# Kernel tuning notes

Measured on AMD Instinct MI355X. Metric: run time of the kernel, lower is better.

## Reference

```python
import math
import jax, jax.numpy as jnp
from jax import lax

D_MODEL = 2048
BATCH = 4
SEQ = 2048
DEPTH = 4

GDN_HEADS = 8
GDN_HEAD_DIM = 128
GDN_WIDTH = GDN_HEADS * GDN_HEAD_DIM
GDN_CONV = 4
GDN_CHUNK = 64
RWKV_HEAD_DIM = 64
RWKV_HEADS = 16
RWKV_WIDTH = RWKV_HEADS * RWKV_HEAD_DIM
RWKV_DECAY_LORA = 96
RWKV_ICLR_LORA = 96
RWKV_SHIFT_COLS = 3 * RWKV_WIDTH + RWKV_DECAY_LORA + RWKV_ICLR_LORA
RWKV_LN_EPS = 64e-5
S5_GROUP = 16
S5_WIDTH = 1024
S5_GROUPS = S5_WIDTH // S5_GROUP
S5_STATE = 64
N_BRANCH = 3
BRANCH_WIDTH = 1024
NORM_EPS = 1e-6

SPLIT_SIZES = (3 * GDN_WIDTH, GDN_WIDTH, GDN_HEADS, GDN_HEADS,
               RWKV_SHIFT_COLS, RWKV_WIDTH,
               S5_WIDTH, S5_WIDTH,
               N_BRANCH * D_MODEL)
IN_COLS = sum(SPLIT_SIZES)


def _split_cols(t, sizes):
    out, start = [], 0
    for s in sizes:
        out.append(t[..., start:start + s])
        start += s
    return out


def rms_norm(x, w, eps=NORM_EPS):
    xf = x.astype(jnp.float32)
    y = xf * lax.rsqrt(jnp.mean(xf * xf, axis=-1, keepdims=True) + eps)
    return (y * w.astype(jnp.float32)).astype(x.dtype)


def l2_normalize(x, eps=1e-6):
    return x * lax.rsqrt(jnp.sum(x * x, axis=-1, keepdims=True) + eps)


def causal_depthwise_conv(x, w):
    k_width, ch = w.shape
    return lax.conv_general_dilated(x, w[:, None, :].astype(x.dtype), window_strides=(1,),
                                    padding=[(k_width - 1, 0)],
                                    dimension_numbers=('NWC', 'WIO', 'NWC'),
                                    feature_group_count=ch)


def _to_chunks(t, n):
    bsz, _, h = t.shape[:3]
    t = t.reshape((bsz, n, GDN_CHUNK, h) + t.shape[3:])
    return t.transpose((1, 0, 3, 2) + tuple(range(4, t.ndim)))


def gated_delta_rule_chunked(q, k, v, beta, g):
    bsz, seq, h, dk = q.shape
    dv = v.shape[-1]
    n = seq // GDN_CHUNK
    q, k, v, beta, g = (_to_chunks(t, n) for t in (q, k, v, beta, g))
    g_cum = jnp.cumsum(g, axis=-1)
    idx = jnp.arange(GDN_CHUNK)
    strict = idx[:, None] > idx[None, :]
    incl = idx[:, None] >= idx[None, :]
    diff = g_cum[..., :, None] - g_cum[..., None, :]
    decay_strict = jnp.exp(jnp.where(strict, diff, -jnp.inf))
    decay_incl = jnp.exp(jnp.where(incl, diff, -jnp.inf))
    k_beta = k * beta[..., None]
    lower = jnp.einsum('nbhcd,nbhsd->nbhcs', k_beta, k) * decay_strict
    eye = jnp.eye(GDN_CHUNK, dtype=q.dtype)
    t_mat = lax.linalg.triangular_solve(eye + lower, jnp.broadcast_to(eye, lower.shape),
                                        left_side=True, lower=True)
    u = jnp.einsum('nbhcs,nbhse->nbhce', t_mat, v * beta[..., None])
    w = jnp.einsum('nbhcs,nbhsd->nbhcd', t_mat, k_beta * jnp.exp(g_cum)[..., None])
    attn = jnp.einsum('nbhcd,nbhsd->nbhcs', q, k) * decay_incl
    q_dec = q * jnp.exp(g_cum)[..., None]
    g_last = g_cum[..., -1]
    k_dec = k * jnp.exp(g_last[..., None] - g_cum)[..., None]

    def step(state, xs):
        q_i, k_i, u_i, w_i, a_i, gl_i = xs
        v_new = u_i - jnp.einsum('bhcd,bhde->bhce', w_i, state)
        o_i = (jnp.einsum('bhcd,bhde->bhce', q_i, state)
               + jnp.einsum('bhcs,bhse->bhce', a_i, v_new))
        state = state * jnp.exp(gl_i)[..., None, None] + jnp.einsum('bhcd,bhce->bhde', k_i, v_new)
        return state, o_i

    s0 = jnp.zeros((bsz, h, dk, dv), jnp.float32)
    _, o = lax.scan(step, s0, (q_dec, k_dec, u, w, attn, g_last))
    return o.transpose(1, 0, 3, 2, 4).reshape(bsz, seq, h, dv)


def gdn_branch(qkv, z, b_logit, a_logit, conv_w, a_log, dt_bias, norm_w):
    bsz, seq, _ = qkv.shape
    qkv = jax.nn.silu(causal_depthwise_conv(qkv, conv_w)).astype(jnp.float32)
    q, k, v = jnp.split(qkv, 3, axis=-1)
    hs = (bsz, seq, GDN_HEADS, GDN_HEAD_DIM)
    q = l2_normalize(q.reshape(hs)) * (GDN_HEAD_DIM ** -0.5)
    k = l2_normalize(k.reshape(hs))
    v = v.reshape(hs)
    beta = jax.nn.sigmoid(b_logit.astype(jnp.float32))
    g = -jnp.exp(a_log.astype(jnp.float32)) * jax.nn.softplus(
        a_logit.astype(jnp.float32) + dt_bias.astype(jnp.float32))
    o = gated_delta_rule_chunked(q, k, v, beta, g)
    o = rms_norm(o, norm_w) * jax.nn.silu(z.astype(jnp.float32).reshape(hs))
    return o.reshape(bsz, seq, GDN_WIDTH)


def rwkv7_scan(r, w, k, v, kk, a):
    bsz, seq, h, n = r.shape

    def step(state, xs):
        r_t, w_t, k_t, v_t, kk_t, a_t = xs
        sa = jnp.einsum('bhvk,bhk->bhv', state, -kk_t)
        state = (state * w_t[:, :, None, :] + sa[..., None] * (kk_t * a_t)[:, :, None, :]
                 + v_t[..., None] * k_t[:, :, None, :])
        return state, jnp.einsum('bhvk,bhk->bhv', state, r_t)

    xs = tuple(t.transpose(1, 0, 2, 3) for t in (r, w, k, v, kk, a))
    s0 = jnp.zeros((bsz, h, n, n), jnp.float32)
    _, y = lax.scan(step, s0, xs)
    return y.transpose(1, 0, 2, 3)


def rwkv7_branch(feat, z, mu, w0, w_up, a0, a_up, k_k, k_a, r_k, lnx_w, lnx_b):
    bsz, seq, _ = feat.shape
    f32 = jnp.float32
    feat = feat.astype(f32)
    prev = jnp.pad(feat[:, :-1], ((0, 0), (1, 0), (0, 0)))
    feat = feat + (prev - feat) * mu.astype(f32)
    r, k, v, wl, al = _split_cols(feat, (RWKV_WIDTH,) * 3 + (RWKV_DECAY_LORA, RWKV_ICLR_LORA))
    w_pre = w0.astype(f32) + jnp.tanh(wl) @ w_up.astype(f32)
    decay = jnp.exp(-jnp.exp(-jax.nn.softplus(-w_pre) - 0.5))
    a = jax.nn.sigmoid(a0.astype(f32) + al @ a_up.astype(f32))
    hs = (bsz, seq, RWKV_HEADS, RWKV_HEAD_DIM)
    kk = l2_normalize((k * k_k.astype(f32)).reshape(hs))
    k = k * (1.0 + (a - 1.0) * k_a.astype(f32))
    r, k, v, a, decay = (t.reshape(hs) for t in (r, k, v, a, decay))
    y = rwkv7_scan(r, decay, k, v, kk, a)
    mean = jnp.mean(y, axis=-1, keepdims=True)
    var = jnp.mean(jnp.square(y - mean), axis=-1, keepdims=True)
    y = ((y - mean) * lax.rsqrt(var + RWKV_LN_EPS) * lnx_w.astype(f32).reshape(RWKV_HEADS, RWKV_HEAD_DIM)
         + lnx_b.astype(f32).reshape(RWKV_HEADS, RWKV_HEAD_DIM))
    y = y + jnp.sum(r * k * r_k.astype(f32), axis=-1, keepdims=True) * v
    y = y * jax.nn.silu(z.astype(f32).reshape(hs))
    return y.reshape(bsz, seq, RWKV_WIDTH)


def s5_branch(u, z, a_re, a_im, log_dt, b_re, b_im, c_re, c_im, d_skip, glu_w, glu_b):
    bsz, seq, _ = u.shape
    f32 = jnp.float32
    u = u.astype(f32)
    ug = u.reshape(bsz, seq, S5_GROUPS, S5_GROUP)
    a_re, a_im, b_re, b_im, c_re, c_im = (t.astype(f32) for t in (a_re, a_im, b_re, b_im, c_re, c_im))
    dt = jnp.exp(log_dt.astype(f32))[:, None]
    mag = jnp.exp(a_re * dt)
    ab_re, ab_im = mag * jnp.cos(a_im * dt), mag * jnp.sin(a_im * dt)
    den = a_re * a_re + a_im * a_im
    coef_re = ((ab_re - 1.0) * a_re + ab_im * a_im) / den
    coef_im = (ab_im * a_re - (ab_re - 1.0) * a_im) / den
    bb_re = coef_re[..., None] * b_re - coef_im[..., None] * b_im
    bb_im = coef_re[..., None] * b_im + coef_im[..., None] * b_re
    bu_re = jnp.einsum('gpc,blgc->blgp', bb_re, ug)
    bu_im = jnp.einsum('gpc,blgc->blgp', bb_im, ug)
    shp = (1, seq, S5_GROUPS, S5_STATE)
    a_re_t = jnp.broadcast_to(ab_re, shp)
    a_im_t = jnp.broadcast_to(ab_im, shp)

    def combine(e1, e2):
        a1r, a1i, b1r, b1i = e1
        a2r, a2i, b2r, b2i = e2
        return (a1r * a2r - a1i * a2i, a1r * a2i + a1i * a2r,
                a2r * b1r - a2i * b1i + b2r, a2r * b1i + a2i * b1r + b2i)

    _, _, s_re, s_im = lax.associative_scan(combine, (a_re_t, a_im_t, bu_re, bu_im), axis=1)
    y = jnp.einsum('gcp,blgp->blgc', c_re, s_re) - jnp.einsum('gcp,blgp->blgc', c_im, s_im)
    y = y.reshape(bsz, seq, S5_WIDTH) + d_skip.astype(f32) * u
    y = jax.nn.gelu(y)
    y = y * jax.nn.sigmoid(y @ glu_w.astype(f32) + glu_b.astype(f32))
    return y * jax.nn.silu(z.astype(f32))


def setup_inputs(seed: int = 0) -> dict:
    key = jax.random.key(seed)
    ks = iter(jax.random.split(key, 40))
    f32 = jnp.float32

    def nrm(shape, s):
        return s * jax.random.normal(next(ks), shape, f32)

    def unif(shape, lo, hi):
        return jax.random.uniform(next(ks), shape, f32, lo, hi)

    gdn_dt = jnp.exp(unif((DEPTH, GDN_HEADS), math.log(1e-3), math.log(1e-1)))
    return {
        "x": nrm((BATCH, SEQ, D_MODEL), 1.0),
        "norm_w": 1.0 + nrm((DEPTH, D_MODEL), 0.02),
        "w_in": nrm((DEPTH, D_MODEL, IN_COLS), D_MODEL ** -0.5),
        "gdn_conv_w": nrm((DEPTH, GDN_CONV, 3 * GDN_WIDTH), GDN_CONV ** -0.5),
        "gdn_a_log": jnp.log(unif((DEPTH, GDN_HEADS), 1.0, 16.0)),
        "gdn_dt_bias": jnp.log(jnp.expm1(gdn_dt)),
        "gdn_norm_w": 1.0 + nrm((DEPTH, GDN_HEAD_DIM), 0.02),
        "rwkv_mu": unif((DEPTH, RWKV_SHIFT_COLS), 0.0, 1.0),
        "rwkv_w0": unif((DEPTH, RWKV_WIDTH), -6.5, -1.5),
        "rwkv_w_up": nrm((DEPTH, RWKV_DECAY_LORA, RWKV_WIDTH), 0.5 * RWKV_DECAY_LORA ** -0.5),
        "rwkv_a0": nrm((DEPTH, RWKV_WIDTH), 0.1),
        "rwkv_a_up": nrm((DEPTH, RWKV_ICLR_LORA, RWKV_WIDTH), 0.5 * RWKV_ICLR_LORA ** -0.5),
        "rwkv_k_k": 0.85 + nrm((DEPTH, RWKV_WIDTH), 0.05),
        "rwkv_k_a": 1.0 + nrm((DEPTH, RWKV_WIDTH), 0.05),
        "rwkv_r_k": nrm((DEPTH, RWKV_HEADS, RWKV_HEAD_DIM), 0.1),
        "rwkv_lnx_w": 1.0 + nrm((DEPTH, RWKV_WIDTH), 0.02),
        "rwkv_lnx_b": nrm((DEPTH, RWKV_WIDTH), 0.02),
        "s5_a_re": -0.5 + nrm((DEPTH, S5_GROUPS, S5_STATE), 0.01),
        "s5_a_im": jnp.pi * jnp.arange(S5_STATE, dtype=f32)[None, None, :] + nrm((DEPTH, S5_GROUPS, S5_STATE), 0.01),
        "s5_log_dt": unif((DEPTH, S5_GROUPS), math.log(1e-3), math.log(1e-1)),
        "s5_b_re": nrm((DEPTH, S5_GROUPS, S5_STATE, S5_GROUP), (2 * S5_GROUP) ** -0.5),
        "s5_b_im": nrm((DEPTH, S5_GROUPS, S5_STATE, S5_GROUP), (2 * S5_GROUP) ** -0.5),
        "s5_c_re": nrm((DEPTH, S5_GROUPS, S5_GROUP, S5_STATE), (2 * S5_STATE) ** -0.5),
        "s5_c_im": nrm((DEPTH, S5_GROUPS, S5_GROUP, S5_STATE), (2 * S5_STATE) ** -0.5),
        "s5_d": nrm((DEPTH, S5_WIDTH), 1.0),
        "s5_glu_w": nrm((DEPTH, S5_WIDTH, S5_WIDTH), S5_WIDTH ** -0.5),
        "s5_glu_b": nrm((DEPTH, S5_WIDTH), 0.02),
# ... rest of the reference not shown
```

## Files before the change

kernel.hip:

```cpp
#include <hip/hip_runtime.h>
#include <hip/hip_cooperative_groups.h>
#include <cstdio>
#include <cstdint>
namespace cg = cooperative_groups;
namespace pg8 {
#define PG8_LAS __attribute__((address_space(3)))
typedef unsigned short bf16_t;
typedef short bf16x8 __attribute__((ext_vector_type(8)));
typedef float f32x4 __attribute__((ext_vector_type(4)));
typedef unsigned u32x4 __attribute__((ext_vector_type(4)));
constexpr int BM = 256, BK = 64, HALF = 128, HTB = HALF * BK * 2  , STAGE_BYTES = 8 * HTB, NXCD = 8, WGM = 8;

__host__ __device__ __forceinline__ int lds_byte(int r, int c) { const int st = (r >> 4) * 2 + (c >> 5), rr = r & 15, cc = c & 31, ob = rr * 64 + cc * 2; return st * 1024 + (ob ^ (((ob >> 9) & 1) << 5)); }
__host__ __device__ __forceinline__ void stage_rc(int b, int& R, int& C) { const int st = b / 1024, sb = b % 1024, swz = sb ^ (((sb >> 9) & 1) << 5); R = (st >> 1) * 16 + swz / 64; C = (st & 1) * 32 + (swz % 64) / 2; }
__host__ __device__ __forceinline__ int perm32(int rho) { const int n = rho >> 4, i = rho & 15; return 8 * (i >> 2) + 4 * n + (i & 3); }

struct Unit { int pm, pn; };
struct Gemm { const bf16_t* A; const bf16_t* Bt; int M, N, K; };

struct StaticOrder {
    int nM, nN, nwg, G, c;
    __host__ __device__ void init(int M, int N, int G_, int c_) { nM = M / BM; nN = N / BM; nwg = nM * nN; G = G_; c = c_; }
    __host__ __device__ bool next(int i, Unit& u) const {
        const long L = (long)i * G + c; if (L >= nwg) return false;
// ... 126 lines not shown
            PG8_WAIT_L(8); PG8_BAR; PG8_WAIT_L(0); PG8_MMA(0, 0, At, B0); PG8_BAR; PG8_SCHED;
            PG8_LDB(B1, 1, 1); PG8_STAGE(PG8_SB(1, 0), b3, voffB);
            PG8_BAR; PG8_WAIT_L(0); PG8_MMA(0, 1, At, B1); PG8_BAR;
            PG8_LDA(At, 1, 1); PG8_STAGE(PG8_SA(1, 0), a3, voffA);
            PG8_BAR; PG8_WAIT_L(0); PG8_MMA(1, 0, At, B0); PG8_BAR; PG8_SCHED;
            PG8_STAGE(PG8_SB(1, 1), b3 + hstep, voffB);
            PG8_WAIT_V(6); PG8_BAR; PG8_MMA(1, 1, At, B1); PG8_BAR;
            }
        }
        if constexpr (ALIGN_EPI) { if (wr == 0) PG8_BAR; }
        if constexpr (!Epi::AFTER_DRAIN) { E(acc, cur, wr, wc, fr, fq); S.done(cur); }
        if (!has_next) break;
#pragma unroll
        for (int a = 0; a < 2; ++a)
#pragma unroll
            for (int b = 0; b < 2; ++b)
#pragma unroll
                for (int m = 0; m < 4; ++m)
#pragma unroll
                    for (int n = 0; n < 2; ++n) acc[a][b][m][n] = (f32x4){0.f, 0.f, 0.f, 0.f};
        cur = nxt; cA = nA; cB = nB; ++ui;
        if constexpr (ALIGN_EPI) { if (wr == 1) PG8_BAR; }
    }
    PG8_WAIT_V(0);
    if constexpr (!ALIGN_EPI) { if (wr == 0) PG8_BAR; }
    PG8_BAR;
    if constexpr (Epi::AFTER_DRAIN) { E.fused(acc, cur, wr, wc, fr, fq, lds, wid, lane); S.done(cur); }
#undef PG8_SA
#undef PG8_SB
#undef PG8_STAGE
#undef PG8_LDA
#undef PG8_LDB
#undef PG8_MMA
#undef PG8_WAIT_V
#undef PG8_WAIT_L
#undef PG8_BAR
#undef PG8_SCHED
}
}

#define GAS __attribute__((address_space(1)))
#define LAS __attribute__((address_space(3)))
typedef unsigned short bf16;
typedef unsigned u32x4 __attribute__((ext_vector_type(4)));
typedef unsigned u32x2 __attribute__((ext_vector_type(2)));
typedef float f32x4 __attribute__((ext_vector_type(4)));
typedef float f32x2 __attribute__((ext_vector_type(2)));

constexpr int NBATCH = 4, SEQ = 2048, TOK = NBATCH * SEQ, DM = 2048, DEPTH = 4;
constexpr int NIN = 16592, NINP = 16640;
constexpr int C_GQKV = 0, C_GZ = 3072, C_GB = 4096, C_GA = 4104, C_RF = 4112, C_RZ = 7376, C_SU = 8400, C_SZ = 9424, C_GATE = 10448;
constexpr int NWAVES = 8, NTHREADS = 512;
constexpr int LDS_BYTES = 147456;
constexpr int PH_PER_LAYER = 7, NPHASES = 1 + DEPTH * PH_PER_LAYER;

constexpr size_t MiB = 1u << 20;
constexpr size_t WS_WIN = 0, WS_WGLU = 260 * MiB, WS_WBR = 268 * MiB, WS_WOUT = 316 * MiB, WS_XN = 348 * MiB, WS_PROJ = 380 * MiB;
constexpr size_t WS_GQ = 640 * MiB, WS_GK = 672 * MiB, WS_GV = 704 * MiB, WS_GEG = 736 * MiB, WS_GBE = 737 * MiB, WS_GO = 738 * MiB;
constexpr size_t WS_RR = 770 * MiB, WS_RW = 802 * MiB, WS_RK = 834 * MiB, WS_RV = 866 * MiB, WS_RKK = 898 * MiB, WS_RKA = 930 * MiB, WS_RBON = 962 * MiB, WS_RY = 963 * MiB;
constexpr size_t WS_SY = 995 * MiB, WS_OBR = 1011 * MiB, WS_ACCF = 1059 * MiB, WS_MRG = 1123 * MiB, WS_CTL = 1155 * MiB, WS_END = 1156 * MiB;
constexpr size_t CTL_ZERO_BYTES = 65536;
constexpr int MISC_OFF = 147392;
static_assert((size_t)DEPTH * NINP * DM * 2 == 260 * MiB && (size_t)TOK * NINP * 2 == 260 * MiB, "ws map");

__device__ __forceinline__ unsigned f2bf(float f) { unsigned u = __builtin_bit_cast(unsigned, f); return (u + 0x7fffu + ((u >> 16) & 1u)) >> 16; }
__device__ __forceinline__ unsigned pk2(float lo, float hi) { return f2bf(lo) | (f2bf(hi) << 16); }
__device__ __forceinline__ float bflo(unsigned w) { return __builtin_bit_cast(float, w << 16); }
__device__ __forceinline__ float bfhi(unsigned w) { return __builtin_bit_cast(float, w & 0xffff0000u); }
__device__ __forceinline__ float bf1(bf16 h) { return __builtin_bit_cast(float, (unsigned)h << 16); }
__device__ __forceinline__ float sigmoidf_(float x) { return 1.f / (1.f + __expf(-x)); }
__device__ __forceinline__ float siluf_(float x) { return x / (1.f + __expf(-x)); }
__device__ __forceinline__ float softplusf_(float x) { return x > 20.f ? x : log1pf(expf(x)); }
__device__ __forceinline__ float gelu_tanh(float y) { const float t = 0.7978845608028654f * (y + 0.044715f * y * y * y); const float th = 1.f - 2.f / (1.f + __expf(2.f * t)); return 0.5f * y * (1.f + th); }
template <int CTRL> __device__ __forceinline__ float dppf(float v) { return __builtin_bit_cast(float, __builtin_amdgcn_update_dpp(0, __builtin_bit_cast(int, v), CTRL, 0xF, 0xF, true)); }
__device__ __forceinline__ float allred8(float v) { v += dppf<0xB1>(v); v += dppf<0x4E>(v); v += dppf<0x141>(v); return v; }
__device__ __forceinline__ float allred16(float v) { v = allred8(v); v += dppf<0x140>(v); return v; }
__device__ __forceinline__ float wave_sum(float v) {
#pragma unroll
    for (int o = 1; o < 64; o <<= 1) v += __shfl_xor(v, o);
    return v;
}
__device__ __forceinline__ void unpack8(const u32x4 w, float (&f)[8]) { f[0] = bflo(w.x); f[1] = bfhi(w.x); f[2] = bflo(w.y); f[3] = bfhi(w.y); f[4] = bflo(w.z); f[5] = bfhi(w.z); f[6] = bflo(w.w); f[7] = bfhi(w.w); }
__device__ __forceinline__ u32x4 pack8(const float (&f)[8]) { u32x4 w; w.x = pk2(f[0], f[1]); w.y = pk2(f[2], f[3]); w.z = pk2(f[4], f[5]); w.w = pk2(f[6], f[7]); return w; }

namespace pg8 {
struct EpiGlu {
    static constexpr bool PERM = true, AFTER_DRAIN = false;
    const bf16* Y1; const bf16* PROJ; const float* bias; bf16* O;
    __device__ __forceinline__ void operator()(const f32x4 (&acc)[2][2][4][2], const Unit& u, int wr, int wc, int fr, int fq) const {
        int row0 = u.pm * BM + wr * 64 + fr, col0 = u.pn * BM + wc * 32 + 8 * fq;
        asm volatile("" : "+v"(row0), "+v"(col0));
#pragma unroll
        for (int bj = 0; bj < 2; ++bj) {
            const int col = col0 + bj * HALF;
            const f32x4 b0 = *(const f32x4*)(bias + col), b1 = *(const f32x4*)(bias + col + 4);
#pragma unroll
            for (int ai = 0; ai < 2; ++ai)
#pragma unroll
                for (int m = 0; m < 4; ++m) {
                    const size_t row = (size_t)(row0 + ai * HALF + m * 16);
                    const u32x4 y8 = *(const u32x4*)(Y1 + row * 1024 + col), z8 = *(const u32x4*)(PROJ + row * NINP + C_SZ + col);
                    float y[8], z[8], o[8]; unpack8(y8, y); unpack8(z8, z);
                    const f32x4 v0 = acc[ai][bj][m][0] + b0, v1 = acc[ai][bj][m][1] + b1;
                    const float a[8] = {v0[0], v0[1], v0[2], v0[3], v1[0], v1[1], v1[2], v1[3]};
#pragma unroll
                    for (int e = 0; e < 8; ++e) o[e] = y[e] * sigmoidf_(a[e]) * siluf_(z[e]);
                    *(u32x4*)(O + row * 1024 + col) = pack8(o);
                    asm volatile("" ::: "memory");
                }
        }
    }
};
struct EpiBranch {
    static constexpr bool PERM = true, AFTER_DRAIN = false;
    const bf16* PROJ; const float* gate_b; float* ACCF; bf16* MRG;
    __device__ __forceinline__ void operator()(const f32x4 (&acc)[2][2][4][2], const Unit& u, int wr, int wc, int fr, int fq) const {
        const int br = u.pm >> 5, pm = u.pm & 31, pn = u.pn & 7;
        int row0 = pm * BM + wr * 64 + fr, col0 = pn * BM + wc * 32 + 8 * fq;
        asm volatile("" : "+v"(row0), "+v"(col0));
#pragma unroll
        for (int bj = 0; bj < 2; ++bj) {
            const int col = col0 + bj * HALF;
            const f32x4 g0 = *(const f32x4*)(gate_b + br * DM + col), g1 = *(const f32x4*)(gate_b + br * DM + col + 4);
            const float gb[8] = {g0[0], g0[1], g0[2], g0[3], g1[0], g1[1], g1[2], g1[3]};
#pragma unroll
            for (int ai = 0; ai < 2; ++ai)
#pragma unroll
                for (int m = 0; m < 4; ++m) {
                    const size_t row = (size_t)(row0 + ai * HALF + m * 16);
                    const u32x4 l8 = *(const u32x4*)(PROJ + row * NINP + C_GATE + br * DM + col);
                    float gl[8], o[8]; unpack8(l8, gl);
                    const f32x4 v0 = acc[ai][bj][m][0], v1 = acc[ai][bj][m][1];
                    const float a[8] = {v0[0], v0[1], v0[2], v0[3], v1[0], v1[1], v1[2], v1[3]};
#pragma unroll
                    for (int e = 0; e < 8; ++e) o[e] = sigmoidf_(gl[e] + gb[e]) * a[e];
                    float* ap = ACCF + row * DM + col;
                    if (br > 0) { const f32x4 p0 = *(const f32x4*)ap, p1 = *(const f32x4*)(ap + 4);
                        o[0] += p0[0]; o[1] += p0[1]; o[2] += p0[2]; o[3] += p0[3]; o[4] += p1[0]; o[5] += p1[1]; o[6] += p1[2]; o[7] += p1[3]; }
                    if (br < 2) { *(f32x4*)ap = (f32x4){o[0], o[1], o[2], o[3]}; *(f32x4*)(ap + 4) = (f32x4){o[4], o[5], o[6], o[7]}; }
                    else *(u32x4*)(MRG + row * DM + col) = pack8(o);
                    asm volatile("" ::: "memory");
                }
        }
    }
};
struct EpiResid {
    static constexpr bool PERM = true, AFTER_DRAIN = false;
    const float* base; float* out;
    __device__ __forceinline__ void operator()(const f32x4 (&acc)[2][2][4][2], const Unit& u, int wr, int wc, int fr, int fq) const {
        int row0 = u.pm * BM + wr * 64 + fr, col0 = u.pn * BM + wc * 32 + 8 * fq;
        asm volatile("" : "+v"(row0), "+v"(col0));
#pragma unroll
        for (int ai = 0; ai < 2; ++ai)
#pragma unroll
            for (int m = 0; m < 4; ++m)
#pragma unroll
                for (int bj = 0; bj < 2; ++bj) {
                    const size_t off = (size_t)(row0 + ai * HALF + m * 16) * DM + col0 + bj * HALF;
                    const f32x4 p0 = *(const f32x4*)(base + off), p1 = *(const f32x4*)(base + off + 4);
                    *(f32x4*)(out + off) = p0 + acc[ai][bj][m][0]; *(f32x4*)(out + off + 4) = p1 + acc[ai][bj][m][1];
                }
    }
};
struct BranchOrder {
    StaticOrder base;
    __device__ bool next(int i, Unit& u) const { Unit t; const int r = i / 3, br = i - 3 * r; if (!base.next(r, t)) return false; u.pm = br * 32 + t.pm; u.pn = br * 8 + t.pn; return true; }
    __device__ __forceinline__ void a_ready(const Unit&) const {}
    __device__ __forceinline__ void done(const Unit&) const {}
};
}

#define XB_TMO      128
#define XB_XCNT(j)  (256  + 64 * (j))
#define XB_XSUB(j)  (1280 + 64 * (j))
#define XB_XGEN(j)  (2304 + 64 * (j))
#define XB_TOP      3328
#define XB_TOPGEN   3392
#define XCD_BAR_WORDS 3456
#define XB_SPIN_CAP (1u << 18)

__device__ __forceinline__ unsigned xb_ld(unsigned* p)              { return __hip_atomic_load(p, __ATOMIC_RELAXED, __HIP_MEMORY_SCOPE_AGENT); }
__device__ __forceinline__ unsigned xb_add(unsigned* p, unsigned v) { return __hip_atomic_fetch_add(p, v, __ATOMIC_RELAXED, __HIP_MEMORY_SCOPE_AGENT); }
__device__ __forceinline__ unsigned xb_xcc_id() { return (unsigned)__builtin_amdgcn_s_getreg((3 << 11) | 20) & 0xFu; }
#define XB_SPIN(cond, bar) do { unsigned _sp = 0; while (cond) { __builtin_amdgcn_s_sleep(1); \
    if ((++_sp & 255u) == 0u) { if (xb_ld(&(bar)[XB_TMO])) break; if (_sp > XB_SPIN_CAP) { atomicAdd(&(bar)[XB_TMO], 1u); break; } } } } while (0)

struct XcdBarrier {
    unsigned* bar; unsigned x;
    volatile LAS unsigned* st;
};

__device__ __forceinline__ XcdBarrier xcd_barrier_post(unsigned* bar, volatile LAS unsigned* st) {
    XcdBarrier b; b.bar = bar; b.x = xb_xcc_id(); b.st = st;
    if (threadIdx.x == 0) (void)xb_add(&bar[XB_XCNT(b.x)], 1u);
    return b;
}
__device__ __forceinline__ void xcd_barrier_complete(unsigned* bar, unsigned x, unsigned& nloc, unsigned& nx) {
    const unsigned G = gridDim.x * gridDim.y * gridDim.z;
    unsigned sum, cnt, mine, sp = 0u;
    for (;;) {
        sum = 0u; cnt = 0u; mine = 0u;
#pragma unroll
        for (unsigned j = 0; j < 16; ++j) { const unsigned c = xb_ld(&bar[XB_XCNT(j)]); sum += c; cnt += (c > 0u) ? 1u : 0u; mine = (j == x) ? c : mine; }
        if (sum == G) break;
        __builtin_amdgcn_s_sleep(1);
        if ((++sp & 255u) == 0u) { if (xb_ld(&bar[XB_TMO])) break; if (sp > XB_SPIN_CAP) { atomicAdd(&bar[XB_TMO], 1u); break; } }
    }
    nloc = mine > 0u ? mine : 1u; nx = cnt > 0u ? cnt : 1u;
}

__device__ __forceinline__ void xcd_barrier(const XcdBarrier& b) {
    asm volatile("s_waitcnt vmcnt(0)" ::: "memory");
    __syncthreads();
    if (threadIdx.x == 0) {
        unsigned* bar = b.bar;
        __builtin_amdgcn_s_waitcnt(0);
        unsigned nloc = b.st[0], nx = b.st[1];
        if (nloc == 0u) { xcd_barrier_complete(bar, b.x, nloc, nx); b.st[0] = nloc; b.st[1] = nx; }
        const unsigned old = xb_add(&bar[XB_XSUB(b.x)], 1u);
        const unsigned gen = old / nloc;
        if (old + 1u == (gen + 1u) * nloc) {
            __builtin_amdgcn_fence(__ATOMIC_RELEASE, "agent");
            asm volatile("s_waitcnt vmcnt(0)" ::: "memory");
            const unsigned og = xb_add(&bar[XB_TOP], 1u);
            const unsigned tg = og / nx;
            if (og + 1u == (tg + 1u) * nx) xb_add(&bar[XB_TOPGEN], 1u);
            else XB_SPIN(xb_ld(&bar[XB_TOPGEN]) == tg, bar);
            __builtin_amdgcn_fence(__ATOMIC_ACQUIRE, "agent");
            xb_add(&bar[XB_XGEN(b.x)], 1u);
            asm volatile("s_waitcnt vmcnt(0)" ::: "memory");
        } else {
            XB_SPIN(xb_ld(&bar[XB_XGEN(b.x)]) == gen, bar);
            __builtin_amdgcn_fence(__ATOMIC_ACQUIRE, "agent");
            asm volatile("s_waitcnt vmcnt(0)" ::: "memory");
        }
    }
    __syncthreads();
}

struct Args { const float* in[31]; float* out; unsigned char* ws; int ph_lo, ph_hi; };
struct Ctx { int tid, lane, wave, vcu, G, gw, NGW; LAS unsigned char* lds; unsigned char* ws; };

__device__ __forceinline__ void transpose_item(const float* W, int K, int N, bf16* WT, LAS float* scr, int kb, int nb, int lane) {
    const int k0 = 64 * kb, n0 = 64 * nb, nq = 4 * (lane & 15), kr = lane >> 4; const bool nv = n0 + nq < N;
    f32x4 v[16];
#pragma unroll
    for (int i = 0; i < 16; ++i) v[i] = nv ? *(const f32x4*)(W + (size_t)(k0 + 4 * i + kr) * N + n0 + nq) : (f32x4){0.f, 0.f, 0.f, 0.f};
#pragma unroll
    for (int i = 0; i < 16; ++i) { LAS float* d = scr + (4 * i + kr) * 65 + nq; d[0] = v[i].x; d[1] = v[i].y; d[2] = v[i].z; d[3] = v[i].w; }
    asm volatile("s_waitcnt lgkmcnt(0)" ::: "memory");
    const int c = lane & 7;
#pragma unroll
    for (int j = 0; j < 8; ++j) { const int nn = (lane >> 3) + 8 * j; const LAS float* s = scr + (8 * c) * 65 + nn;
        u32x4 o; o.x = pk2(s[0 * 65], s[1 * 65]); o.y = pk2(s[2 * 65], s[3 * 65]); o.z = pk2(s[4 * 65], s[5 * 65]); o.w = pk2(s[6 * 65], s[7 * 65]);
        *(u32x4*)(WT + (size_t)(n0 + nn) * K + k0 + 8 * c) = o; }
    asm volatile("s_waitcnt lgkmcnt(0)" ::: "memory");
}

__device__ __forceinline__ void rms_row(const float* xrow, const float* w, bf16* obf, float* of32, int lane) {
    f32x4 v[8]; float s = 0.f;
#pragma unroll
    for (int j = 0; j < 8; ++j) { v[j] = *(const f32x4*)(xrow + 4 * lane + 256 * j); s += (v[j].x * v[j].x + v[j].y * v[j].y) + (v[j].z * v[j].z + v[j].w * v[j].w); }
    const float r = 1.f / sqrtf(wave_sum(s) * (1.f / DM) + 1e-6f);
#pragma unroll
    for (int j = 0; j < 8; ++j) { const f32x4 ww = *(const f32x4*)(w + 4 * lane + 256 * j); const f32x4 o = v[j] * r * ww;
        if (obf) { u32x2 p; p.x = pk2(o.x, o.y); p.y = pk2(o.z, o.w); *(u32x2*)(obf + 4 * lane + 256 * j) = p; }
        else *(f32x4*)(of32 + 4 * lane + 256 * j) = o; }
}

__device__ __forceinline__ void phase0(const Ctx& F, const Args& a) {
    LAS float* scr = (LAS float*)(F.lds + F.wave * 16640);
    constexpr int I_IN = 32 * 260, I_GLU = 16 * 16, I_BR = 16 * 32, I_OUT = 32 * 32, IL = I_IN + I_GLU + 3 * I_BR + I_OUT;
    bf16* WIN = (bf16*)(F.ws + WS_WIN); bf16* WGLU = (bf16*)(F.ws + WS_WGLU); bf16* WBR = (bf16*)(F.ws + WS_WBR); bf16* WOUT = (bf16*)(F.ws + WS_WOUT);
    for (int it = F.gw; it < DEPTH * IL; it += F.NGW) {
        const int l = it / IL; int r = it - l * IL;
        if (r < I_IN) { transpose_item(a.in[2] + (size_t)l * DM * NIN, DM, NIN, WIN + (size_t)l * NINP * DM, scr, r / 260, r % 260, F.lane); continue; } r -= I_IN;
        if (r < I_GLU) { transpose_item(a.in[25] + (size_t)l * 1024 * 1024, 1024, 1024, WGLU + (size_t)l * 1024 * 1024, scr, r / 16, r % 16, F.lane); continue; } r -= I_GLU;
        if (r < 3 * I_BR) { const int br = r / I_BR, r2 = r - br * I_BR;
            transpose_item(a.in[28] + (size_t)(l * 3 + br) * 1024 * DM, 1024, DM, WBR + (size_t)(l * 3 + br) * DM * 1024, scr, r2 / 32, r2 % 32, F.lane); continue; } r -= 3 * I_BR;
        transpose_item(a.in[29] + (size_t)l * DM * DM, DM, DM, WOUT + (size_t)l * DM * DM, scr, r / 32, r % 32, F.lane);
    }
    bf16* XN = (bf16*)(F.ws + WS_XN);
    for (int m = F.gw; m < TOK; m += F.NGW) rms_row(a.in[0] + (size_t)m * DM, a.in[1], XN + (size_t)m * DM, nullptr, F.lane);
}

__device__ __forceinline__ void prep_gdn(const Ctx& F, const Args& a, int l) {
    const bf16* PROJ = (const bf16*)(F.ws + WS_PROJ);
    float* GQ = (float*)(F.ws + WS_GQ); float* GK = (float*)(F.ws + WS_GK); float* GV = (float*)(F.ws + WS_GV); float* GEG = (float*)(F.ws + WS_GEG); float* GBE = (float*)(F.ws + WS_GBE);
    const float* cw = a.in[3] + (size_t)l * 4 * 3072;
    for (int it = F.gw; it < 2048; it += F.NGW) {
        const int h = it & 7, ch = (it >> 3) & 63, b = it >> 9;
        const int t0 = ch * 32; const int c = 2 * F.lane;
        float w[3][4][2], hist[3][3][2];
#pragma unroll
        for (int p = 0; p < 3; ++p)
#pragma unroll
            for (int j = 0; j < 4; ++j) { const f32x2 ww = *(const f32x2*)(cw + j * 3072 + p * 1024 + h * 128 + c); w[p][j][0] = ww.x; w[p][j][1] = ww.y; }
#pragma unroll
        for (int p = 0; p < 3; ++p)
#pragma unroll
            for (int j = 0; j < 3; ++j) { const int t = t0 - 3 + j; unsigned x = 0u;
                if (t >= 0) x = *(const unsigned*)(PROJ + (size_t)(b * SEQ + t) * NINP + C_GQKV + p * 1024 + h * 128 + c);
                hist[p][j][0] = bflo(x); hist[p][j][1] = bfhi(x); }
        const float alog = a.in[4][l * 8 + h], dtb = a.in[5][l * 8 + h]; const float aexp = expf(alog);
        for (int tt = 0; tt < 32; ++tt) {
            const size_t tok = (size_t)(b * SEQ + t0 + tt);
            float o[3][2];
#pragma unroll
            for (int p = 0; p < 3; ++p) {
                const unsigned x = *(const unsigned*)(PROJ + tok * NINP + C_GQKV + p * 1024 + h * 128 + c);
                const float x0 = bflo(x), x1 = bfhi(x);
                const float y0 = w[p][0][0] * hist[p][0][0] + w[p][1][0] * hist[p][1][0] + w[p][2][0] * hist[p][2][0] + w[p][3][0] * x0;
                const float y1 = w[p][0][1] * hist[p][0][1] + w[p][1][1] * hist[p][1][1] + w[p][2][1] * hist[p][2][1] + w[p][3][1] * x1;
                hist[p][0][0] = hist[p][1][0]; hist[p][1][0] = hist[p][2][0]; hist[p][2][0] = x0;
                hist[p][0][1] = hist[p][1][1]; hist[p][1][1] = hist[p][2][1]; hist[p][2][1] = x1;
                o[p][0] = siluf_(y0); o[p][1] = siluf_(y1);
            }
            const float sq = wave_sum(o[0][0] * o[0][0] + o[0][1] * o[0][1]), sk = wave_sum(o[1][0] * o[1][0] + o[1][1] * o[1][1]);
            const float rq = 0.08838834764831845f / sqrtf(sq + 1e-6f), rk = 1.f / sqrtf(sk + 1e-6f);
            const size_t off = tok * 1024 + h * 128 + c;
            *(f32x2*)(GQ + off) = (f32x2){o[0][0] * rq, o[0][1] * rq};
            *(f32x2*)(GK + off) = (f32x2){o[1][0] * rk, o[1][1] * rk};
            *(f32x2*)(GV + off) = (f32x2){o[2][0], o[2][1]};
            if (F.lane == 0) {
                const float bl = bf1(PROJ[tok * NINP + C_GB + h]), al = bf1(PROJ[tok * NINP + C_GA + h]);
                GBE[tok * 8 + h] = sigmoidf_(bl);
                GEG[tok * 8 + h] = expf(-aexp * softplusf_(al + dtb));
            }
        }
    }
}

__device__ __forceinline__ float mix2(unsigned c, unsigned p, float mu0, float mu1, float& o1) {
    const float c0 = bflo(c), c1 = bfhi(c), p0 = bflo(p), p1 = bfhi(p);
    o1 = c1 + (p1 - c1) * mu1; return c0 + (p0 - c0) * mu0;
}
// ... 236 lines not shown
    }
    se[w * 128 + p] = sr; se[w * 128 + 64 + p] = si;
    __syncthreads();
    {
        float pr = abr, pi = abi;
#pragma unroll
        for (int i = 0; i < 8; ++i) { const float nr = pr * pr - pi * pi, ni = 2.f * pr * pi; pr = nr; pi = ni; }
        sr = 0.f; si = 0.f;
        for (int j = 0; j < w; ++j) { const float er = se[j * 128 + p], ei = se[j * 128 + 64 + p]; const float nr = pr * sr - pi * si + er, ni = pr * si + pi * sr + ei; sr = nr; si = ni; }
    }
    {
        bf16 ucur = up[(size_t)tl * NINP + c], unxt = up[(size_t)(4 + tl) * NINP + c];
        for (int t = 0; t < 256; t += 16) {
#pragma unroll
            for (int sub = 0; sub < 4; ++sub) {
                uall[sub * 64 + F.lane] = bf1(ucur);
                WFENCE();
                const int tn = (t + 4 * sub + 8 < 256) ? t + 4 * sub + 8 : t + 4 * sub;
                const bf16 unn = up[(size_t)(tn + tl) * NINP + c];
#pragma unroll
                for (int j = 0; j < 4; ++j) {
                    float br = 0.f, bi = 0.f;
#pragma unroll
                    for (int q = 0; q < 4; ++q) { const f32x4 u4 = *(const LAS f32x4*)(uall + sub * 64 + j * 16 + 4 * q);
#pragma unroll
                        for (int e = 0; e < 4; ++e) { br += Bre[4 * q + e] * u4[e]; bi += Bim[4 * q + e] * u4[e]; } }
                    const float nr = abr * sr - abi * si + br, ni = abr * si + abi * sr + bi; sr = nr; si = ni;
                    sbuf[(sub * 4 + j) * S5_SROW + p] = (bf16)f2bf(sr); sbuf[(sub * 4 + j) * S5_SROW + 64 + p] = (bf16)f2bf(si);
                }
                ucur = unxt; unxt = unn;
            }
            WFENCE();
            f32x4 acc = {0.f, 0.f, 0.f, 0.f};
#pragma unroll
            for (int m = 0; m < 4; ++m) { const bf16x8_t af = *(const LAS bf16x8_t*)(sbuf + c * S5_SROW + 32 * m + 8 * tl);
                acc = __builtin_amdgcn_mfma_f32_16x16x32_bf16(af, Cf[m], acc, 0, 0, 0); }
#pragma unroll
            for (int r = 0; r < 4; ++r) { const int st = 4 * tl + r; const float y = acc[r] + dsk * uall[st * 16 + c];
                SY[((size_t)b * SEQ + tw + t + st) * 1024 + g * 16 + c] = (bf16)f2bf(gelu_tanh(y)); }
            WFENCE();
        }
    }
    __syncthreads();
}

__device__ __forceinline__ void scan_phase(const Ctx& F, const Args& a, int l) {
    for (int r5 = 0; r5 < 1 + ((REPM >> 9) & 1); ++r5) for (int vb = F.vcu; vb < 256; vb += F.G) s5_block(F, a, l, vb);
    for (int rg_ = 0; rg_ < 1 + ((REPM >> 10) & 1); ++rg_) for (int vb = F.vcu; vb < 256; vb += F.G) {
        if (vb < 128) { gdn_block(F, vb); if (REPM & 2048) gdn_block(F, vb); }
        else { rwkv_block(F, vb - 128); if (REPM & 4096) rwkv_block(F, vb - 128); }
    }
}

__device__ __forceinline__ void post_phase(const Ctx& F, const Args& a, int l) {
    const bf16* PROJ = (const bf16*)(F.ws + WS_PROJ); bf16* OBR = (bf16*)(F.ws + WS_OBR);
    const float* GO = (const float*)(F.ws + WS_GO); const float* RY = (const float*)(F.ws + WS_RY); const float* RV = (const float*)(F.ws + WS_RV); const float* RBON = (const float*)(F.ws + WS_RBON);
    const int c0 = 16 * F.lane;
    float nw[16], lw[16], lb[16];
#pragma unroll
    for (int e = 0; e < 16; ++e) { nw[e] = a.in[6][l * 128 + (c0 & 127) + e]; lw[e] = a.in[15][l * 1024 + c0 + e]; lb[e] = a.in[16][l * 1024 + c0 + e]; }
    for (int tok = F.gw; tok < TOK; tok += F.NGW) {
        { float o[16];
#pragma unroll
          for (int q = 0; q < 4; ++q) { const f32x4 v = *(const f32x4*)(GO + (size_t)tok * 1024 + c0 + 4 * q); o[4 * q] = v.x; o[4 * q + 1] = v.y; o[4 * q + 2] = v.z; o[4 * q + 3] = v.w; }
          float ss = 0.f;
#pragma unroll
          for (int e = 0; e < 16; ++e) ss += o[e] * o[e];
          ss = allred8(ss);
          const float rs = 1.f / sqrtf(ss * (1.f / 128.f) + 1e-6f);
          float z[16]; { float z0[8], z1[8]; unpack8(*(const u32x4*)(PROJ + (size_t)tok * NINP + C_GZ + c0), z0); unpack8(*(const u32x4*)(PROJ + (size_t)tok * NINP + C_GZ + c0 + 8), z1);
#pragma unroll
              for (int e = 0; e < 8; ++e) { z[e] = z0[e]; z[8 + e] = z1[e]; } }
          float r0[8], r1[8];
#pragma unroll
          for (int e = 0; e < 8; ++e) { r0[e] = o[e] * rs * nw[e] * siluf_(z[e]); r1[e] = o[8 + e] * rs * nw[8 + e] * siluf_(z[8 + e]); }
          *(u32x4*)(OBR + (size_t)tok * 1024 + c0) = pack8(r0); *(u32x4*)(OBR + (size_t)tok * 1024 + c0 + 8) = pack8(r1); }
        { float y[16], v[16];
#pragma unroll
          for (int q = 0; q < 4; ++q) { const f32x4 t = *(const f32x4*)(RY + (size_t)tok * 1024 + c0 + 4 * q); y[4 * q] = t.x; y[4 * q + 1] = t.y; y[4 * q + 2] = t.z; y[4 * q + 3] = t.w;
              const f32x4 w = *(const f32x4*)(RV + (size_t)tok * 1024 + c0 + 4 * q); v[4 * q] = w.x; v[4 * q + 1] = w.y; v[4 * q + 2] = w.z; v[4 * q + 3] = w.w; }
          float s = 0.f;
#pragma unroll
          for (int e = 0; e < 16; ++e) s += y[e];
          s += dppf<0xB1>(s); s += dppf<0x4E>(s);
          const float mean = s * (1.f / 64.f); float q2 = 0.f;
#pragma unroll
          for (int e = 0; e < 16; ++e) { const float d = y[e] - mean; q2 += d * d; }
          q2 += dppf<0xB1>(q2); q2 += dppf<0x4E>(q2);
          const float rs = 1.f / sqrtf(q2 * (1.f / 64.f) + 64e-5f);
          const float bon = RBON[(size_t)tok * 16 + (c0 >> 6)];
          float z[16]; { float z0[8], z1[8]; unpack8(*(const u32x4*)(PROJ + (size_t)tok * NINP + C_RZ + c0), z0); unpack8(*(const u32x4*)(PROJ + (size_t)tok * NINP + C_RZ + c0 + 8), z1);
#pragma unroll
              for (int e = 0; e < 8; ++e) { z[e] = z0[e]; z[8 + e] = z1[e]; } }
          float r0[8], r1[8];
#pragma unroll
          for (int e = 0; e < 8; ++e) { r0[e] = ((y[e] - mean) * rs * lw[e] + lb[e] + bon * v[e]) * siluf_(z[e]); r1[e] = ((y[8 + e] - mean) * rs * lw[8 + e] + lb[8 + e] + bon * v[8 + e]) * siluf_(z[8 + e]); }
          bf16* ob = OBR + (size_t)TOK * 1024 + (size_t)tok * 1024 + c0;
          *(u32x4*)ob = pack8(r0); *(u32x4*)(ob + 8) = pack8(r1); }
    }
}

#ifndef PHM
#define PHM 0xFFFF
#endif
#ifndef REPM
#define REPM 0
#endif
__global__ void __launch_bounds__(NTHREADS, 2) hybrid_fwd(Args a) {
    extern __shared__ __attribute__((aligned(16))) unsigned char lds_raw[];
    Ctx F;
    F.lds = (LAS unsigned char*)lds_raw; F.ws = a.ws;
    F.G = gridDim.x; { const int bx = blockIdx.x; F.vcu = (F.G % 8 == 0) ? (bx % 8) * (F.G / 8) + bx / 8 : bx; }
    F.NGW = F.G * NWAVES;
    cg::grid_group grid = cg::this_grid();
    if (threadIdx.x < 8) ((volatile LAS unsigned*)(F.lds + MISC_OFF))[threadIdx.x] = 0u;
    __syncthreads();
    XcdBarrier bar = xcd_barrier_post((unsigned*)(a.ws + WS_CTL), (volatile LAS unsigned*)(F.lds + MISC_OFF));
    bf16* XN = (bf16*)(a.ws + WS_XN); bf16* PROJ = (bf16*)(a.ws + WS_PROJ);
    int rep = 0;
    for (int ph = a.ph_lo; ph < a.ph_hi; ) {
        { int t_ = threadIdx.x; asm volatile("" : "+v"(t_)); F.tid = t_; F.lane = t_ & 63; F.wave = __builtin_amdgcn_readfirstlane(t_ >> 6); F.gw = F.vcu * NWAVES + F.wave; }
        if (ph == 0) { if (PHM & 1) phase0(F, a);
            if (REPM & 128) { if (!rep) { rep = 1; __syncthreads(); continue; } rep = 0; } }
        else {
            const int l = (ph - 1) / PH_PER_LAYER, k = (ph - 1) % PH_PER_LAYER;
            if (k == 0 && (PHM & 2)) {
                pg8::Gemm g{XN, (const bf16*)(a.ws + WS_WIN) + (size_t)l * NINP * DM, TOK, NINP, DM}; pg8::StaticOrder S; S.init(TOK, NINP, F.G, (int)blockIdx.x);
                pg8::EpiBf16<0> E{PROJ, NINP, nullptr, 0, 0, 1.f};
                pg8::gemm_phase<pg8::EpiBf16<0>, pg8::StaticOrder, true, true>(F.lds, g, S, E);
            } else if (k == 1) { prep_gdn(F, a, l); if (REPM & 8192) prep_gdn(F, a, l); prep_rwkv(F, a, l); if (REPM & 16384) prep_rwkv(F, a, l); }
            else if (k == 2) { if (PHM & 16) scan_phase(F, a, l); }
            else if (k == 3 && (PHM & 32)) {
                if (PHM & 256) post_phase(F, a, l);
                __syncthreads();
                pg8::Gemm g{(const bf16*)(a.ws + WS_SY), (const bf16*)(a.ws + WS_WGLU) + (size_t)l * 1024 * 1024, TOK, 1024, 1024}; pg8::StaticOrder S; S.init(TOK, 1024, F.G, (int)blockIdx.x);
                pg8::EpiGlu E{(const bf16*)(a.ws + WS_SY), PROJ, a.in[26] + l * 1024, (bf16*)(a.ws + WS_OBR) + (size_t)2 * TOK * 1024};
                pg8::gemm_phase<pg8::EpiGlu, pg8::StaticOrder, true, true>(F.lds, g, S, E);
            } else if (k == 4 && (PHM & 64)) {
                pg8::Gemm g{(const bf16*)(a.ws + WS_OBR), (const bf16*)(a.ws + WS_WBR) + (size_t)l * 3 * DM * 1024, 3 * TOK, 3 * DM, 1024};
                pg8::BranchOrder S; S.base.init(TOK, DM, F.G, (int)blockIdx.x);
                pg8::EpiBranch E{PROJ, a.in[27] + (size_t)l * 3 * DM, (float*)(a.ws + WS_ACCF), (bf16*)(a.ws + WS_MRG)};
                pg8::gemm_phase<pg8::EpiBranch, pg8::BranchOrder, true, true>(F.lds, g, S, E);
            } else if (k == 5 && (PHM & 128)) {
                pg8::Gemm g{(const bf16*)(a.ws + WS_MRG), (const bf16*)(a.ws + WS_WOUT) + (size_t)l * DM * DM, TOK, DM, DM}; pg8::StaticOrder S; S.init(TOK, DM, F.G, (int)blockIdx.x);
                pg8::EpiResid E{l == 0 ? a.in[0] : a.out, a.out};
                pg8::gemm_phase<pg8::EpiResid, pg8::StaticOrder, true, true>(F.lds, g, S, E);
            } else if (k == 6) {
                if (l + 1 < DEPTH) { for (int m = F.gw; m < TOK; m += F.NGW) rms_row(a.out + (size_t)m * DM, a.in[1] + (size_t)(l + 1) * DM, XN + (size_t)m * DM, nullptr, F.lane); }
                else { for (int m = F.gw; m < TOK; m += F.NGW) rms_row(a.out + (size_t)m * DM, a.in[30], nullptr, a.out + (size_t)m * DM, F.lane); }
            }
            if (REPM && !rep && ((REPM >> k) & 1)) { rep = 1; __syncthreads(); continue; }
            rep = 0;
        }
        if (ph + 1 < a.ph_hi) {
            if (ph == 0) { __threadfence(); grid.sync(); __builtin_amdgcn_fence(__ATOMIC_ACQUIRE, "agent"); }
            else xcd_barrier(bar);
            if (REPM & 256) xcd_barrier(bar);
        }
        ++ph;
    }
}

#ifndef MK_MULTI
#define MK_MULTI 0
#endif
extern "C" void kernel_launch(void* const* d_in, const int* in_sizes, int n_in, void* d_out, int out_size, void* d_ws, size_t ws_size, hipStream_t stream) {
    static int grid = 0;
    if (grid == 0) {
        if (n_in != 31 || out_size != TOK * DM || ws_size < WS_END) { fprintf(stderr, "kernel_launch: unexpected shapes (n_in %d out %d ws %zu)\n", n_in, out_size, ws_size); grid = -1; return; }
        int dev = 0, cus = 0, per_cu = 0;
        hipGetDevice(&dev); hipDeviceGetAttribute(&cus, hipDeviceAttributeMultiprocessorCount, dev);
        if (hipFuncSetAttribute((const void*)hybrid_fwd, hipFuncAttributeMaxDynamicSharedMemorySize, LDS_BYTES) != hipSuccess) { fprintf(stderr, "kernel_launch: hipFuncSetAttribute failed\n"); grid = -1; return; }
        if (hipOccupancyMaxActiveBlocksPerMultiprocessor(&per_cu, (const void*)hybrid_fwd, NTHREADS, LDS_BYTES) != hipSuccess || per_cu < 1) per_cu = 1;
        (void)hipGetLastError();
        grid = cus * per_cu;
        fprintf(stderr, "kernel_launch: grid %d (cus %d x %d)\n", grid, cus, per_cu);
    }
    if (grid < 0) return;
    if (hipMemsetAsync((char*)d_ws + WS_CTL, 0, CTL_ZERO_BYTES, stream) != hipSuccess) { fprintf(stderr, "kernel_launch: memset failed\n"); return; }
    Args a{};
    for (int i = 0; i < 31; ++i) a.in[i] = (const float*)d_in[i];
    a.out = (float*)d_out; a.ws = (unsigned char*)d_ws;
#if MK_MULTI
    for (int ph = 0; ph < NPHASES; ++ph) { a.ph_lo = ph; a.ph_hi = ph + 1; hipLaunchKernelGGL(hybrid_fwd, dim3(grid), dim3(NTHREADS), LDS_BYTES, stream, a); }
#else
    a.ph_lo = 0; a.ph_hi = NPHASES;
    void* args[] = {&a};
    const hipError_t e = hipLaunchCooperativeKernel((const void*)hybrid_fwd, dim3(grid), dim3(NTHREADS), args, LDS_BYTES, stream);
    if (e != hipSuccess) fprintf(stderr, "kernel_launch: cooperative launch failed: %s (grid %d)\n", hipGetErrorString(e), grid);
#endif
}
```

Before: 6.947 ms.

## Fuse RMSNorm into residual GEMM epilogue and overlap post-phase with GLU GEMM

Removes the separate per-layer RMSNorm phase. The output-projection epilogue now writes the weighted but unscaled bf16 normalised input and accumulates per-row sum of squares with fixed-point 64-bit atomics. The input-projection GEMM epilogue then applies the per-row rsqrt scale. On large grids it also splits blocks, so the first 128 run the GLU GEMM while the rest run post_phase concurrently, saving one grid-wide barrier per layer. The costs are extra atomics, fixed-point quantisation of the sum of squares, and a change in bf16 rounding order, since the scale is now applied after the matmul.

```diff
diff --git a/kernel.hip b/kernel.hip
--- a/kernel.hip
+++ b/kernel.hip
@@ -202,14 +202,14 @@
 constexpr int C_GQKV = 0, C_GZ = 3072, C_GB = 4096, C_GA = 4104, C_RF = 4112, C_RZ = 7376, C_SU = 8400, C_SZ = 9424, C_GATE = 10448;
 constexpr int NWAVES = 8, NTHREADS = 512;
 constexpr int LDS_BYTES = 147456;
-constexpr int PH_PER_LAYER = 7, NPHASES = 1 + DEPTH * PH_PER_LAYER;
+constexpr int PH_PER_LAYER = 6, NPHASES = 2 + DEPTH * PH_PER_LAYER;
 
 constexpr size_t MiB = 1u << 20;
 constexpr size_t WS_WIN = 0, WS_WGLU = 260 * MiB, WS_WBR = 268 * MiB, WS_WOUT = 316 * MiB, WS_XN = 348 * MiB, WS_PROJ = 380 * MiB;
 constexpr size_t WS_GQ = 640 * MiB, WS_GK = 672 * MiB, WS_GV = 704 * MiB, WS_GEG = 736 * MiB, WS_GBE = 737 * MiB, WS_GO = 738 * MiB;
 constexpr size_t WS_RR = 770 * MiB, WS_RW = 802 * MiB, WS_RK = 834 * MiB, WS_RV = 866 * MiB, WS_RKK = 898 * MiB, WS_RKA = 930 * MiB, WS_RBON = 962 * MiB, WS_RY = 963 * MiB;
 constexpr size_t WS_SY = 995 * MiB, WS_OBR = 1011 * MiB, WS_ACCF = 1059 * MiB, WS_MRG = 1123 * MiB, WS_CTL = 1155 * MiB, WS_END = 1156 * MiB;
-constexpr size_t CTL_ZERO_BYTES = 65536;
+constexpr size_t CTL_SS = 65536, CTL_ZERO_BYTES = CTL_SS + (size_t)DEPTH * TOK * 8;
 constexpr int MISC_OFF = 147392;
 static_assert((size_t)DEPTH * NINP * DM * 2 == 260 * MiB && (size_t)TOK * NINP * 2 == 260 * MiB, "ws map");
 
@@ -296,20 +296,45 @@
 };
 struct EpiResid {
     static constexpr bool PERM = true, AFTER_DRAIN = false;
-    const float* base; float* out;
+    const float* base; float* out; bf16* xn; const float* nw; unsigned long long* ss;
     __device__ __forceinline__ void operator()(const f32x4 (&acc)[2][2][4][2], const Unit& u, int wr, int wc, int fr, int fq) const {
         int row0 = u.pm * BM + wr * 64 + fr, col0 = u.pn * BM + wc * 32 + 8 * fq;
         asm volatile("" : "+v"(row0), "+v"(col0));
 #pragma unroll
         for (int ai = 0; ai < 2; ++ai)
 #pragma unroll
-            for (int m = 0; m < 4; ++m)
+            for (int m = 0; m < 4; ++m) {
+                const int row = row0 + ai * HALF + m * 16; float sq = 0.f;
 #pragma unroll
                 for (int bj = 0; bj < 2; ++bj) {
-                    const size_t off = (size_t)(row0 + ai * HALF + m * 16) * DM + col0 + bj * HALF;
-                    const f32x4 p0 = *(const f32x4*)(base + off), p1 = *(const f32x4*)(base + off + 4);
-                    *(f32x4*)(out + off) = p0 + acc[ai][bj][m][0]; *(f32x4*)(out + off + 4) = p1 + acc[ai][bj][m][1];
+                    const size_t off = (size_t)row * DM + col0 + bj * HALF;
+                    const f32x4 o0 = *(const f32x4*)(base + off) + acc[ai][bj][m][0], o1 = *(const f32x4*)(base + off + 4) + acc[ai][bj][m][1];
+                    *(f32x4*)(out + off) = o0; *(f32x4*)(out + off + 4) = o1;
+                    if (xn) { const f32x4 w0 = *(const f32x4*)(nw + col0 + bj * HALF), w1 = *(const f32x4*)(nw + col0 + bj * HALF + 4);
+                        sq += (o0.x * o0.x + o0.y * o0.y) + (o0.z * o0.z + o0.w * o0.w) + (o1.x * o1.x + o1.y * o1.y) + (o1.z * o1.z + o1.w * o1.w);
+                        u32x4 p; p.x = pk2(o0.x * w0.x, o0.y * w0.y); p.y = pk2(o0.z * w0.z, o0.w * w0.w); p.z = pk2(o1.x * w1.x, o1.y * w1.y); p.w = pk2(o1.z * w1.z, o1.w * w1.w);
+                        *(u32x4*)(xn + off) = p; }
                 }
+                if (xn) { sq += __shfl_xor(sq, 16); sq += __shfl_xor(sq, 32); if (fq == 0) atomicAdd(ss + row, (unsigned long long)(sq * 65536.f + 0.5f)); }
+                asm volatile("" ::: "memory");
+            }
+    }
+};
+struct EpiBf16Rs {
+    static constexpr bool PERM = true, AFTER_DRAIN = false;
+    bf16* O; int ldc; const unsigned long long* ss;
+    __device__ __forceinline__ void operator()(const f32x4 (&acc)[2][2][4][2], const Unit& u, int wr, int wc, int fr, int fq) const {
+        int row0 = u.pm * BM + wr * 64 + fr, col0 = u.pn * BM + wc * 32 + 8 * fq;
+        asm volatile("" : "+v"(row0), "+v"(col0));
+#pragma unroll
+        for (int ai = 0; ai < 2; ++ai)
+#pragma unroll
+            for (int m = 0; m < 4; ++m) { const int row = row0 + ai * HALF + m * 16; const float rs = 1.f / sqrtf((float)ss[row] * (1.f / (65536.f * DM)) + 1e-6f);
+                bf16* rowp = O + (size_t)row * ldc + col0;
+#pragma unroll
+                for (int bj = 0; bj < 2; ++bj) { const f32x4 v0 = acc[ai][bj][m][0] * rs, v1 = acc[ai][bj][m][1] * rs;
+                    u32x4 w; w.x = cvt_pk_bf16(v0[0], v0[1]); w.y = cvt_pk_bf16(v0[2], v0[3]); w.z = cvt_pk_bf16(v1[0], v1[1]); w.w = cvt_pk_bf16(v1[2], v1[3]);
+                    *(u32x4*)(rowp + bj * HALF) = w; } }
     }
 };
 struct BranchOrder {
@@ -407,15 +432,17 @@
     asm volatile("s_waitcnt lgkmcnt(0)" ::: "memory");
 }
 
-__device__ __forceinline__ void rms_row(const float* xrow, const float* w, bf16* obf, float* of32, int lane) {
+__device__ __forceinline__ void rms_row(const float* xrow, const float* w, bf16* obf, unsigned long long* ss, float* of32, int lane) {
     f32x4 v[8]; float s = 0.f;
 #pragma unroll
     for (int j = 0; j < 8; ++j) { v[j] = *(const f32x4*)(xrow + 4 * lane + 256 * j); s += (v[j].x * v[j].x + v[j].y * v[j].y) + (v[j].z * v[j].z + v[j].w * v[j].w); }
-    const float r = 1.f / sqrtf(wave_sum(s) * (1.f / DM) + 1e-6f);
+    s = wave_sum(s);
+    const float r = obf ? 1.f : 1.f / sqrtf(s * (1.f / DM) + 1e-6f);
 #pragma unroll
     for (int j = 0; j < 8; ++j) { const f32x4 ww = *(const f32x4*)(w + 4 * lane + 256 * j); const f32x4 o = v[j] * r * ww;
         if (obf) { u32x2 p; p.x = pk2(o.x, o.y); p.y = pk2(o.z, o.w); *(u32x2*)(obf + 4 * lane + 256 * j) = p; }
         else *(f32x4*)(of32 + 4 * lane + 256 * j) = o; }
+    if (obf && lane == 0) *ss = (unsigned long long)(s * 65536.f + 0.5f);
 }
 
 __device__ __forceinline__ void phase0(const Ctx& F, const Args& a) {
@@ -431,7 +458,8 @@
         transpose_item(a.in[29] + (size_t)l * DM * DM, DM, DM, WOUT + (size_t)l * DM * DM, scr, r / 32, r % 32, F.lane);
     }
     bf16* XN = (bf16*)(F.ws + WS_XN);
-    for (int m = F.gw; m < TOK; m += F.NGW) rms_row(a.in[0] + (size_t)m * DM, a.in[1], XN + (size_t)m * DM, nullptr, F.lane);
+    unsigned long long* SS0 = (unsigned long long*)(F.ws + WS_CTL + CTL_SS);
+    for (int m = F.gw; m < TOK; m += F.NGW) rms_row(a.in[0] + (size_t)m * DM, a.in[1], XN + (size_t)m * DM, SS0 + m, nullptr, F.lane);
 }
 
 __device__ __forceinline__ void prep_gdn(const Ctx& F, const Args& a, int l) {
@@ -774,14 +802,14 @@
     }
 }
 
-__device__ __forceinline__ void post_phase(const Ctx& F, const Args& a, int l) {
+__device__ __forceinline__ void post_phase(const Ctx& F, const Args& a, int l, int gw, int ngw) {
     const bf16* PROJ = (const bf16*)(F.ws + WS_PROJ); bf16* OBR = (bf16*)(F.ws + WS_OBR);
     const float* GO = (const float*)(F.ws + WS_GO); const float* RY = (const float*)(F.ws + WS_RY); const float* RV = (const float*)(F.ws + WS_RV); const float* RBON = (const float*)(F.ws + WS_RBON);
     const int c0 = 16 * F.lane;
     float nw[16], lw[16], lb[16];
 #pragma unroll
     for (int e = 0; e < 16; ++e) { nw[e] = a.in[6][l * 128 + (c0 & 127) + e]; lw[e] = a.in[15][l * 1024 + c0 + e]; lb[e] = a.in[16][l * 1024 + c0 + e]; }
-    for (int tok = F.gw; tok < TOK; tok += F.NGW) {
+    for (int tok = gw; tok < TOK; tok += ngw) {
         { float o[16];
 #pragma unroll
           for (int q = 0; q < 4; ++q) { const f32x4 v = *(const f32x4*)(GO + (size_t)tok * 1024 + c0 + 4 * q); o[4 * q] = v.x; o[4 * q + 1] = v.y; o[4 * q + 2] = v.z; o[4 * q + 3] = v.w; }
@@ -837,27 +865,31 @@
     cg::grid_group grid = cg::this_grid();
     if (threadIdx.x < 8) ((volatile LAS unsigned*)(F.lds + MISC_OFF))[threadIdx.x] = 0u;
     __syncthreads();
+    grid.sync();
     XcdBarrier bar = xcd_barrier_post((unsigned*)(a.ws + WS_CTL), (volatile LAS unsigned*)(F.lds + MISC_OFF));
     bf16* XN = (bf16*)(a.ws + WS_XN); bf16* PROJ = (bf16*)(a.ws + WS_PROJ);
     int rep = 0;
     for (int ph = a.ph_lo; ph < a.ph_hi; ) {
         { int t_ = threadIdx.x; asm volatile("" : "+v"(t_)); F.tid = t_; F.lane = t_ & 63; F.wave = __builtin_amdgcn_readfirstlane(t_ >> 6); F.gw = F.vcu * NWAVES + F.wave; }
-        if (ph == 0) { if (PHM & 1) phase0(F, a);
+        if (ph == NPHASES - 1) { for (int m = F.gw; m < TOK; m += F.NGW) rms_row(a.out + (size_t)m * DM, a.in[30], nullptr, nullptr, a.out + (size_t)m * DM, F.lane); }
+        else if (ph == 0) { if (PHM & 1) phase0(F, a);
             if (REPM & 128) { if (!rep) { rep = 1; __syncthreads(); continue; } rep = 0; } }
         else {
             const int l = (ph - 1) / PH_PER_LAYER, k = (ph - 1) % PH_PER_LAYER;
             if (k == 0 && (PHM & 2)) {
                 pg8::Gemm g{XN, (const bf16*)(a.ws + WS_WIN) + (size_t)l * NINP * DM, TOK, NINP, DM}; pg8::StaticOrder S; S.init(TOK, NINP, F.G, (int)blockIdx.x);
-                pg8::EpiBf16<0> E{PROJ, NINP, nullptr, 0, 0, 1.f};
-                pg8::gemm_phase<pg8::EpiBf16<0>, pg8::StaticOrder, true, true>(F.lds, g, S, E);
+                pg8::EpiBf16Rs E{PROJ, NINP, (const unsigned long long*)(a.ws + WS_CTL + CTL_SS) + (size_t)l * TOK};
+                pg8::gemm_phase<pg8::EpiBf16Rs, pg8::StaticOrder, true, true>(F.lds, g, S, E);
             } else if (k == 1) { prep_gdn(F, a, l); if (REPM & 8192) prep_gdn(F, a, l); prep_rwkv(F, a, l); if (REPM & 16384) prep_rwkv(F, a, l); }
             else if (k == 2) { if (PHM & 16) scan_phase(F, a, l); }
             else if (k == 3 && (PHM & 32)) {
-                if (PHM & 256) post_phase(F, a, l);
-                __syncthreads();
-                pg8::Gemm g{(const bf16*)(a.ws + WS_SY), (const bf16*)(a.ws + WS_WGLU) + (size_t)l * 1024 * 1024, TOK, 1024, 1024}; pg8::StaticOrder S; S.init(TOK, 1024, F.G, (int)blockIdx.x);
-                pg8::EpiGlu E{(const bf16*)(a.ws + WS_SY), PROJ, a.in[26] + l * 1024, (bf16*)(a.ws + WS_OBR) + (size_t)2 * TOK * 1024};
-                pg8::gemm_phase<pg8::EpiGlu, pg8::StaticOrder, true, true>(F.lds, g, S, E);
+                const bool split = F.G >= 192;
+                if (!split) { post_phase(F, a, l, F.gw, F.NGW); __syncthreads(); }
+                if (!split || (int)blockIdx.x < 128) {
+                    pg8::Gemm g{(const bf16*)(a.ws + WS_SY), (const bf16*)(a.ws + WS_WGLU) + (size_t)l * 1024 * 1024, TOK, 1024, 1024}; pg8::StaticOrder S; S.init(TOK, 1024, F.G, (int)blockIdx.x);
+                    pg8::EpiGlu E{(const bf16*)(a.ws + WS_SY), PROJ, a.in[26] + l * 1024, (bf16*)(a.ws + WS_OBR) + (size_t)2 * TOK * 1024};
+                    pg8::gemm_phase<pg8::EpiGlu, pg8::StaticOrder, true, true>(F.lds, g, S, E);
+                } else post_phase(F, a, l, ((int)blockIdx.x - 128) * NWAVES + F.wave, (F.G - 128) * NWAVES);
             } else if (k == 4 && (PHM & 64)) {
                 pg8::Gemm g{(const bf16*)(a.ws + WS_OBR), (const bf16*)(a.ws + WS_WBR) + (size_t)l * 3 * DM * 1024, 3 * TOK, 3 * DM, 1024};
                 pg8::BranchOrder S; S.base.init(TOK, DM, F.G, (int)blockIdx.x);
@@ -865,18 +897,14 @@
                 pg8::gemm_phase<pg8::EpiBranch, pg8::BranchOrder, true, true>(F.lds, g, S, E);
             } else if (k == 5 && (PHM & 128)) {
                 pg8::Gemm g{(const bf16*)(a.ws + WS_MRG), (const bf16*)(a.ws + WS_WOUT) + (size_t)l * DM * DM, TOK, DM, DM}; pg8::StaticOrder S; S.init(TOK, DM, F.G, (int)blockIdx.x);
-                pg8::EpiResid E{l == 0 ? a.in[0] : a.out, a.out};
+                pg8::EpiResid E{l == 0 ? a.in[0] : a.out, a.out, l + 1 < DEPTH ? XN : nullptr, a.in[1] + (size_t)(l + 1 < DEPTH ? l + 1 : 0) * DM, (unsigned long long*)(a.ws + WS_CTL + CTL_SS) + (size_t)(l + 1 < DEPTH ? l + 1 : 0) * TOK};
                 pg8::gemm_phase<pg8::EpiResid, pg8::StaticOrder, true, true>(F.lds, g, S, E);
-            } else if (k == 6) {
-                if (l + 1 < DEPTH) { for (int m = F.gw; m < TOK; m += F.NGW) rms_row(a.out + (size_t)m * DM, a.in[1] + (size_t)(l + 1) * DM, XN + (size_t)m * DM, nullptr, F.lane); }
-                else { for (int m = F.gw; m < TOK; m += F.NGW) rms_row(a.out + (size_t)m * DM, a.in[30], nullptr, a.out + (size_t)m * DM, F.lane); }
             }
             if (REPM && !rep && ((REPM >> k) & 1)) { rep = 1; __syncthreads(); continue; }
             rep = 0;
         }
         if (ph + 1 < a.ph_hi) {
-            if (ph == 0) { __threadfence(); grid.sync(); __builtin_amdgcn_fence(__ATOMIC_ACQUIRE, "agent"); }
-            else xcd_barrier(bar);
+            xcd_barrier(bar);
             if (REPM & 256) xcd_barrier(bar);
         }
         ++ph;
```

After: 6.830 ms. No clear change (-1.7%).
